# Optimization experiments

Hardware: AMD Instinct MI355X
Metric: run time of the kernel (lower is better)

The kernel has to match this reference:

```python
"""Hybrid interleaved decoder trunk (4 layers), post-LayerNorm with DeepNorm residual scaling.

Layer i uses token mixer (i mod 3): 0 = sliding-window GQA with learned attention sinks,
1 = LongNet-style dilated sliding-window attention (3 dilation groups merged by softmax
denominators), 2 = MoBA block-sparse attention with learned top-k block choice.
Every layer is followed by a dense SwiGLU FFN. Each sub-layer: x <- LN(alpha*x + f(x)).
All mixers are causal and use partial rotary (first quarter of each head dim, theta 5e5).

Inputs: x (BATCH, SEQ, D_MODEL) float32, positions (BATCH, SEQ) int32, weights below.
Output: (BATCH, SEQ, D_MODEL).
"""
import jax, jax.numpy as jnp
from jax import lax

D_MODEL = 1024
BATCH = 8
SEQ = 4096
DEPTH = 4

HEAD_DIM = 64
ROT_DIM = HEAD_DIM // 4
ROPE_THETA = 500000.0
N_MIXERS = 3
A_HEADS = D_MODEL // HEAD_DIM
A_KV_HEADS = 4
A_WINDOW = 128
WIN_BLK = 128
B_HEADS = D_MODEL // HEAD_DIM
B_GROUPS = ((128, 1), (512, 4), (2048, 16))
C_HEADS = D_MODEL // HEAD_DIM
MOBA_BLOCK = 256
MOBA_TOPK = 3
MOBA_QCHUNK = 16
D_FF = ((8 * D_MODEL + 3 * 256 - 1) // (3 * 256)) * 256
DN_ALPHA = (2 * DEPTH) ** 0.25
DN_BETA = (8 * DEPTH) ** -0.25
LN_EPS = 1e-5
NEG = -1e30


def layer_norm(x, g, b):
    xf = x.astype(jnp.float32)
    mu = xf.mean(-1, keepdims=True)
    var = jnp.square(xf - mu).mean(-1, keepdims=True)
    return ((xf - mu) * lax.rsqrt(var + LN_EPS) * g.astype(jnp.float32) + b.astype(jnp.float32)).astype(x.dtype)


def rope_tables(positions):
    inv = ROPE_THETA ** (-jnp.arange(0, ROT_DIM, 2, dtype=jnp.float32) / ROT_DIM)
    ang = positions.astype(jnp.float32)[..., None] * inv
    return jnp.cos(ang), jnp.sin(ang)


def apply_rope(x, cos, sin):
    xf = x.astype(jnp.float32)
    half = ROT_DIM // 2
    x1, x2 = xf[..., :half], xf[..., half:ROT_DIM]
    c, s = cos[:, :, None, :], sin[:, :, None, :]
    return jnp.concatenate([x1 * c - x2 * s, x2 * c + x1 * s, xf[..., ROT_DIM:]], axis=-1).astype(x.dtype)


def block_attention(q, k, v, blk, n_back, with_prev, sink=None):
    """Banded causal attention: query at local index t sees keys t-n_back..t.
    q: (B, L, Hq, dh); k, v: (B, L, Hkv, dh); L % blk == 0; n_back <= blk (with_prev)
    or n_back < blk (without). Optional per-head sink logit joins the softmax denominator.
    Returns o (B, L, Hq, dh) float32 and log-sum-exp (B, L, Hq) float32."""
    B, L, Hq, dh = q.shape
    Hkv = k.shape[2]
    G = Hq // Hkv
    nb = L // blk
    qb = q.astype(jnp.float32).reshape(B, nb, blk, Hkv, G, dh)
    kb = k.astype(jnp.float32).reshape(B, nb, blk, Hkv, dh)
    vb = v.astype(jnp.float32).reshape(B, nb, blk, Hkv, dh)
    if with_prev:
        shift = lambda t: jnp.pad(t, ((0, 0), (1, 0), (0, 0), (0, 0), (0, 0)))[:, :-1]
        kb = jnp.concatenate([shift(kb), kb], axis=2)
        vb = jnp.concatenate([shift(vb), vb], axis=2)
    off = blk if with_prev else 0
    nk = kb.shape[2]
    s = jnp.einsum('bnqhgd,bnkhd->bnhgqk', qb, kb) * (dh ** -0.5)
    diff = jnp.arange(blk)[:, None] + off - jnp.arange(nk)[None, :]
    ok = ((diff >= 0) & (diff <= n_back))[None]
    if with_prev:
        ok = ok & ((jnp.arange(nb)[:, None, None] > 0) | (jnp.arange(nk)[None, None, :] >= blk))
    s = jnp.where(ok[None, :, None, None], s, NEG)
    m = s.max(-1)
    if sink is not None:
        sk = sink.astype(jnp.float32).reshape(1, 1, Hkv, G, 1)
        m = jnp.maximum(m, sk)
    p = jnp.exp(s - m[..., None])
    l = p.sum(-1)
    if sink is not None:
        l = l + jnp.exp(sk - m)
    o = jnp.einsum('bnhgqk,bnkhd->bnqhgd', p, vb) / jnp.transpose(l, (0, 1, 4, 2, 3))[..., None]
    lse = jnp.transpose(m + jnp.log(l), (0, 1, 4, 2, 3)).reshape(B, L, Hq)
    return o.reshape(B, L, Hq, dh), lse


def mixer_a(x, w_qkv, b_qkv, sinks, w_o, b_o, cos, sin):
    """Sliding-window (128) grouped-query attention with per-head sinks."""
    B, S, _ = x.shape
    nq, nkv = A_HEADS * HEAD_DIM, A_KV_HEADS * HEAD_DIM
    qkv = x @ w_qkv + b_qkv
    q = apply_rope(qkv[..., :nq].reshape(B, S, A_HEADS, HEAD_DIM), cos, sin)
    k = apply_rope(qkv[..., nq:nq + nkv].reshape(B, S, A_KV_HEADS, HEAD_DIM), cos, sin)
    v = qkv[..., nq + nkv:].reshape(B, S, A_KV_HEADS, HEAD_DIM)
    o, _ = block_attention(q, k, v, WIN_BLK, A_WINDOW - 1, True, sinks)
    return o.reshape(B, S, nq).astype(x.dtype) @ w_o + b_o


def dilated_attention(q, k, v, window, dil):
    """Causal dilated window: query t sees t, t-dil, ..., t-window. Keys gathered by
    stride dil (phase decomposition t = j*dil + r), then a banded window of window//dil."""
    B, S, H, dh = q.shape
    span = dil * WIN_BLK
    S_pad = -(-S // span) * span
    L = S_pad // dil

    def to_phase(t):
        t = jnp.pad(t, ((0, 0), (0, S_pad - S), (0, 0), (0, 0)))
        return jnp.transpose(t.reshape(B, L, dil, H, dh), (0, 2, 1, 3, 4)).reshape(B * dil, L, H, dh)

    o, lse = block_attention(to_phase(q), to_phase(k), to_phase(v), WIN_BLK, window // dil, True)
    o = jnp.transpose(o.reshape(B, dil, L, H, dh), (0, 2, 1, 3, 4)).reshape(B, S_pad, H, dh)[:, :S]
    lse = jnp.transpose(lse.reshape(B, dil, L, H), (0, 2, 1, 3)).reshape(B, S_pad, H)[:, :S]
    return o, lse


def mixer_b(x, w_qkv, w_o, cos, sin):
    """LongNet mixture of dilations; group outputs merged by softmax denominators."""
    B, S, _ = x.shape
    qkv = (x @ w_qkv).reshape(B, S, len(B_GROUPS), 3, B_HEADS, HEAD_DIM)
    outs, lses = [], []
    for g, (window, dil) in enumerate(B_GROUPS):
        q = apply_rope(qkv[:, :, g, 0], cos, sin)
        k = apply_rope(qkv[:, :, g, 1], cos, sin)
        o, lse = dilated_attention(q, k, qkv[:, :, g, 2], window, dil)
        outs.append(o)
        lses.append(lse)
    w = jax.nn.softmax(jnp.stack(lses), axis=0)
    o = jnp.sum(w[..., None] * jnp.stack(outs), axis=0)
    return o.reshape(B, S, B_HEADS * HEAD_DIM).astype(x.dtype) @ w_o


def mixer_c(x, w_qkv, w_o, cos, sin):
    """MoBA: own block (causal) + top-k fully-past blocks chosen by q . mean(k_block)."""
    B, S, _ = x.shape
    H, dh = C_HEADS, HEAD_DIM
    qkv = (x @ w_qkv).reshape(B, S, 3, H, dh)
    q = apply_rope(qkv[:, :, 0], cos, sin)
    k = apply_rope(qkv[:, :, 1], cos, sin)
    v = qkv[:, :, 2]
    S_pad = -(-S // MOBA_BLOCK) * MOBA_BLOCK
    nblk = S_pad // MOBA_BLOCK
    pad = ((0, 0), (0, S_pad - S), (0, 0), (0, 0))
    q, k, v = jnp.pad(q, pad), jnp.pad(k, pad), jnp.pad(v, pad)
    o_self, lse_self = block_attention(q, k, v, MOBA_BLOCK, MOBA_BLOCK - 1, False)
    qf = q.astype(jnp.float32)
    kblk = k.reshape(B, nblk, MOBA_BLOCK, H, dh)
    vblk = v.reshape(B, nblk, MOBA_BLOCK, H, dh)
    kmean = kblk.astype(jnp.float32).mean(axis=2)
    gate = jnp.einsum('bshd,bnhd->bshn', qf, kmean)
    n_past = jnp.arange(S_pad) // MOBA_BLOCK
    gate = jnp.where((jnp.arange(nblk)[None, :] < n_past[:, None])[None, :, None, :], gate, NEG)
    topk = min(MOBA_TOPK, nblk)
    _, idx = lax.top_k(gate, topk)
    valid = jnp.arange(topk)[None, :] < n_past[:, None]
    kbt = jnp.transpose(kblk, (0, 3, 1, 2, 4))
    vbt = jnp.transpose(vblk, (0, 3, 1, 2, 4))
    nc = S_pad // MOBA_QCHUNK
    q_c = jnp.transpose(qf.reshape(B, nc, MOBA_QCHUNK, H, dh), (1, 0, 2, 3, 4))
    i_c = jnp.transpose(idx.reshape(B, nc, MOBA_QCHUNK, H, topk), (1, 0, 2, 3, 4))
    v_c = valid.reshape(nc, MOBA_QCHUNK, topk)
    bi = jnp.arange(B)[:, None, None, None]
    hi = jnp.arange(H)[None, None, :, None]
    scale = dh ** -0.5

    def chunk(args):
        qc, ic, vc = args
        kg = kbt[bi, hi, ic].astype(jnp.float32)
        vg = vbt[bi, hi, ic].astype(jnp.float32)
        s = jnp.einsum('bqhd,bqhjkd->bqhjk', qc, kg) * scale
        s = jnp.where(vc[None, :, None, :, None], s, NEG)
        m = s.max(axis=(-2, -1))
        p = jnp.exp(s - m[..., None, None])
        l = p.sum(axis=(-2, -1))
        o = jnp.einsum('bqhjk,bqhjkd->bqhd', p, vg) / l[..., None]
        return o, m + jnp.log(l)

    o_sel, lse_sel = lax.map(chunk, (q_c, i_c, v_c))
    o_sel = jnp.transpose(o_sel, (1, 0, 2, 3, 4)).reshape(B, S_pad, H, dh)
    lse_sel = jnp.transpose(lse_sel, (1, 0, 2, 3)).reshape(B, S_pad, H)
    m = jnp.maximum(lse_self, lse_sel)
    w1 = jnp.exp(lse_self - m)
    w2 = jnp.exp(lse_sel - m)
    o = (w1[..., None] * o_self + w2[..., None] * o_sel) / (w1 + w2)[..., None]
    return o[:, :S].reshape(B, S, H * dh).astype(x.dtype) @ w_o


def swiglu(x, w_gate_up, w_down):
    gu = x @ w_gate_up
    gate, up = gu[..., :D_FF], gu[..., D_FF:]
    return (jax.nn.silu(gate) * up) @ w_down


def setup_inputs(seed: int = 0) -> dict:
    key = jax.random.key(seed)
    ks = jax.random.split(key, 16)
    n_a = (DEPTH + 2) // 3
    n_b = (DEPTH + 1) // 3
    n_c = DEPTH // 3
    D = D_MODEL
    a_cols = (A_HEADS + 2 * A_KV_HEADS) * HEAD_DIM
    b_cols = len(B_GROUPS) * 3 * B_HEADS * HEAD_DIM
    c_cols = 3 * C_HEADS * HEAD_DIM
    nrm = lambda k, shape, fan_in, s=1.0: jax.random.normal(k, shape, jnp.float32) * (fan_in ** -0.5) * s
    return {
        "x": jax.random.normal(ks[0], (BATCH, SEQ, D), jnp.float32),
        "positions": jnp.broadcast_to(jnp.arange(SEQ, dtype=jnp.int32), (BATCH, SEQ)),
        "ln_g": 1.0 + 0.02 * jax.random.normal(ks[1], (DEPTH, 2, D), jnp.float32),
        "ln_b": 0.02 * jax.random.normal(ks[2], (DEPTH, 2, D), jnp.float32),
        "a_w_qkv": nrm(ks[3], (n_a, D, a_cols), D),
        "a_b_qkv": 0.02 * jax.random.normal(ks[4], (n_a, a_cols), jnp.float32),
        "a_sinks": 0.5 * jax.random.normal(ks[5], (n_a, A_HEADS), jnp.float32),
        "a_w_o": nrm(ks[6], (n_a, A_HEADS * HEAD_DIM, D), A_HEADS * HEAD_DIM, DN_BETA),
        "a_b_o": 0.02 * jax.random.normal(ks[7], (n_a, D), jnp.float32),
        "b_w_qkv": nrm(ks[8], (n_b, D, b_cols), D),
        "b_w_o": nrm(ks[9], (n_b, B_HEADS * HEAD_DIM, D), B_HEADS * HEAD_DIM, DN_BETA),
        "c_w_qkv": nrm(ks[10], (n_c, D, c_cols), D),
        "c_w_o": nrm(ks[11], (n_c, C_HEADS * HEAD_DIM, D), C_HEADS * HEAD_DIM, DN_BETA),
        "w_gate_up": nrm(ks[12], (DEPTH, D, 2 * D_FF), D),
        "w_down": nrm(ks[13], (DEPTH, D_FF, D), D_FF, DN_BETA),
    }


def reference(x, positions, ln_g, ln_b, a_w_qkv, a_b_qkv, a_sinks, a_w_o, a_b_o,
              b_w_qkv, b_w_o, c_w_qkv, c_w_o, w_gate_up, w_down):
    cos, sin = rope_tables(positions)
    for i in range(DEPTH):
        kind, j = i % N_MIXERS, i // N_MIXERS
        if kind == 0:
            h = mixer_a(x, a_w_qkv[j], a_b_qkv[j], a_sinks[j], a_w_o[j], a_b_o[j], cos, sin)
        elif kind == 1:
            h = mixer_b(x, b_w_qkv[j], b_w_o[j], cos, sin)
        else:
            h = mixer_c(x, c_w_qkv[j], c_w_o[j], cos, sin)
        x = layer_norm(DN_ALPHA * x + h, ln_g[i, 0], ln_b[i, 0])
        x = layer_norm(DN_ALPHA * x + swiglu(x, w_gate_up[i], w_down[i]), ln_g[i, 1], ln_b[i, 1])
    return x
```

## Files before the change

kernel.hip:

```cpp
#include <hip/hip_runtime.h>
#include <hip/hip_cooperative_groups.h>
#include <cstdio>
#include <cstdint>
namespace cg = cooperative_groups;

#define LAS __attribute__((address_space(3)))
typedef unsigned short bf16_t;
typedef short bf16x8 __attribute__((ext_vector_type(8)));
typedef float f32x4 __attribute__((ext_vector_type(4)));
typedef float f32x2 __attribute__((ext_vector_type(2)));
typedef float f32x16 __attribute__((ext_vector_type(16)));
typedef unsigned u32x4 __attribute__((ext_vector_type(4)));
typedef unsigned u32x2 __attribute__((ext_vector_type(2)));
typedef short s16x4 __attribute__((ext_vector_type(4)));
typedef __bf16 bf16x2_t __attribute__((ext_vector_type(2)));

#ifndef MK_MULTI
#define MK_MULTI 0
#endif

constexpr int BATCH = 8, SEQ = 4096, DM = 1024, MTOK = BATCH * SEQ, DFF = 2816, HD = 64, DEPTH = 4;
constexpr float DN_ALPHA = 1.6817928305074290861f;
constexpr float LN_EPS = 1e-5f;
constexpr float LOG2E = 1.4426950408889634f;
// ... 185 lines not shown
#pragma unroll
        for (int ab = 0; ab < 4; ++ab) {
            const int ai = ab >> 1, m0 = (ab & 1) * 2;
            f32x4 xr[2][2][2];
            if (xres) {
#pragma unroll
                for (int mm = 0; mm < 2; ++mm) { const size_t off = (size_t)(u.pm * BM + ai * HALF + wr * 64 + (m0 + mm) * 16 + fr) * DM + col0;
#pragma unroll
                    for (int bj = 0; bj < 2; ++bj)
#pragma unroll
                        for (int n = 0; n < 2; ++n) xr[mm][bj][n] = *(const f32x4*)(xres + off + bj * HALF + 4 * n); }
            } else {
                u32x4 xh[2][2], xl8[2];
#pragma unroll
                for (int mm = 0; mm < 2; ++mm) { const size_t off = (size_t)(u.pm * BM + ai * HALF + wr * 64 + (m0 + mm) * 16 + fr) * DM + col0;
#pragma unroll
                    for (int bj = 0; bj < 2; ++bj) xh[mm][bj] = *(const u32x4*)(xn + off + bj * HALF);
                    xl8[mm] = rd_lo ? *(const u32x4*)(xlo + (((size_t)(u.pm * 4 + u.pn) * 8 + ai * 4 + (m0 + mm)) * 512 + (wid * 64 + lane)) * 8) : (u32x4){0u, 0u, 0u, 0u}; }
#pragma unroll
                for (int mm = 0; mm < 2; ++mm)
#pragma unroll
                    for (int bj = 0; bj < 2; ++bj)
#pragma unroll
                        for (int n = 0; n < 2; ++n)
#pragma unroll
                            for (int i = 0; i < 2; ++i) { const unsigned h = xh[mm][bj][2 * n + i];
                                const f32x2 lr = i ? __builtin_amdgcn_cvt_pk_f32_bf8((int)xl8[mm][bj * 2 + n], true) : __builtin_amdgcn_cvt_pk_f32_bf8((int)xl8[mm][bj * 2 + n], false);
                                xr[mm][bj][n][2 * i] = __uint_as_float(h << 16) + lr[0] * (1.0f / 4096.0f); xr[mm][bj][n][2 * i + 1] = __uint_as_float(h & 0xffff0000u) + lr[1] * (1.0f / 4096.0f); }
            }
#pragma unroll
            for (int mm = 0; mm < 2; ++mm) { const int m = m0 + mm;
#pragma unroll
                for (int bj = 0; bj < 2; ++bj)
#pragma unroll
                    for (int n = 0; n < 2; ++n) acc[ai][bj][m][n] += xr[mm][bj][n] * DN_ALPHA;
                asm volatile("" : "+v"(acc[ai][0][m][0]), "+v"(acc[ai][0][m][1]), "+v"(acc[ai][1][m][0]), "+v"(acc[ai][1][m][1])); }
            asm volatile("" ::: "memory");
        }
        st.run(acc, u, wr, wc, fr, fq, lds, wid, lane);
        f32x4 gv[2][2], bt[2][2];
#pragma unroll
        for (int bj = 0; bj < 2; ++bj)
#pragma unroll
            for (int n = 0; n < 2; ++n) { gv[bj][n] = *(const f32x4*)(gamma + col0 + bj * HALF + 4 * n); bt[bj][n] = *(const f32x4*)(beta + col0 + bj * HALF + 4 * n); }
#pragma unroll
        for (int ai = 0; ai < 2; ++ai)
#pragma unroll
            for (int m = 0; m < 4; ++m) { const int r = ai * HALF + wr * 64 + m * 16 + fr; const f32x2 sr = S[r]; const size_t off = (size_t)(u.pm * BM + r) * DM + col0; u32x4 wl8;
#pragma unroll
                for (int bj = 0; bj < 2; ++bj) {
                    const f32x4 y0 = (acc[ai][bj][m][0] - sr.x) * sr.y * gv[bj][0] + bt[bj][0], y1 = (acc[ai][bj][m][1] - sr.x) * sr.y * gv[bj][1] + bt[bj][1];
                    if (out) { *(f32x4*)(out + off + bj * HALF) = y0; *(f32x4*)(out + off + bj * HALF + 4) = y1; }
                    u32x4 w; w.x = cvtpk(y0[0], y0[1]); w.y = cvtpk(y0[2], y0[3]); w.z = cvtpk(y1[0], y1[1]); w.w = cvtpk(y1[2], y1[3]);
                    *(u32x4*)(xn + off + bj * HALF) = w;
                    { int d0 = __builtin_amdgcn_cvt_pk_bf8_f32((y0[0] - __uint_as_float(w.x << 16)) * 4096.0f, (y0[1] - __uint_as_float(w.x & 0xffff0000u)) * 4096.0f, 0, false);
                      d0 = __builtin_amdgcn_cvt_pk_bf8_f32((y0[2] - __uint_as_float(w.y << 16)) * 4096.0f, (y0[3] - __uint_as_float(w.y & 0xffff0000u)) * 4096.0f, d0, true);
                      int d1 = __builtin_amdgcn_cvt_pk_bf8_f32((y1[0] - __uint_as_float(w.z << 16)) * 4096.0f, (y1[1] - __uint_as_float(w.z & 0xffff0000u)) * 4096.0f, 0, false);
                      d1 = __builtin_amdgcn_cvt_pk_bf8_f32((y1[2] - __uint_as_float(w.w << 16)) * 4096.0f, (y1[3] - __uint_as_float(w.w & 0xffff0000u)) * 4096.0f, d1, true);
                      wl8[bj * 2] = (unsigned)d0; wl8[bj * 2 + 1] = (unsigned)d1; }
                    }
                if (wr_lo) *(u32x4*)(xlo + (((size_t)(u.pm * 4 + u.pn) * 8 + ai * 4 + m) * 512 + (wid * 64 + lane)) * 8) = wl8; }
        asm volatile("s_waitcnt lgkmcnt(0)" ::: "memory"); __builtin_amdgcn_s_barrier(); asm volatile("" ::: "memory");
    }
};
struct OneRound {
    StaticOrder S; int round;
    __device__ bool next(int i, Unit& u) const { return (i == 0) && S.next(round, u); }
};

template <class Epi, class Sched, bool ALIGN_EPI = false, bool SP2 = false>
__device__ __forceinline__ void gemm_phase(LAS unsigned char* lds, const Gemm g, const Sched& S, const Epi& E) {
    int tid_ = threadIdx.x; asm volatile("" : "+v"(tid_));
    const int tid = tid_, wid = __builtin_amdgcn_readfirstlane(tid >> 6), lane = tid & 63, wr = wid >> 2, wc = wid & 3, fr = lane & 15, fq = lane >> 4;
    const bf16_t* gA_ = g.A; const bf16_t* gB_ = g.Bt; asm volatile("" : "+s"(gA_), "+s"(gB_));
    const int K = g.K, nt = K / BK;
    unsigned voffA[2], voffB[2];
#pragma unroll
    for (int i = 0; i < 2; ++i) { int R, C; stage_rc(tid * 16 + i * 8192, R, C); const int Rb = Epi::PERM ? ((R & ~31) + perm32(R & 31)) : R;
        voffA[i] = (unsigned)(R * K + C) * 2u; voffB[i] = (unsigned)(Rb * K + C) * 2u; }
    const size_t kstep = (size_t)(BK * 2);
    const size_t hstep = (size_t)HALF * K * 2;
    const size_t tstep = 2 * hstep;
    const unsigned ldsw = (unsigned)wid * 1024u;
    const int aoff = lds_byte(wr * 64 + fr, fq * 8), boff = lds_byte(wc * 32 + fr, fq * 8);
#define PG8_SA(b, h) (((b) * 2 + (h)) * HTB)
#define PG8_SB(b, h) ((4 + (b) * 2 + (h)) * HTB)
#define PG8_STAGE(bufoff, gbase, voff) do { _Pragma("unroll") for (int _i = 0; _i < 2; ++_i) \
        __builtin_amdgcn_global_load_lds((const unsigned*)((const char*)(gbase) + (voff)[_i]), (LAS unsigned*)(lds + (bufoff) + ldsw + _i * 8192), 16, 0, 0); } while (0)
#define PG8_LDA(dst, b, h) do { _Pragma("unroll") for (int m = 0; m < 4; ++m) _Pragma("unroll") for (int k = 0; k < 2; ++k) dst[m][k] = *(const LAS bf16x8*)(lds + PG8_SA(b, h) + aoff + m * 2048 + k * 1024); } while (0)
#define PG8_LDB(dst, b, h) do { _Pragma("unroll") for (int n = 0; n < 2; ++n) _Pragma("unroll") for (int k = 0; k < 2; ++k) dst[n][k] = *(const LAS bf16x8*)(lds + PG8_SB(b, h) + boff + n * 2048 + k * 1024); } while (0)
#define PG8_MMA(ai, bj, At, Bt) do { __builtin_amdgcn_s_setprio(1); _Pragma("unroll") for (int m = 0; m < 4; ++m) _Pragma("unroll") for (int n = 0; n < 2; ++n) _Pragma("unroll") for (int k = 0; k < 2; ++k) \
        acc[ai][bj][m][n] = __builtin_amdgcn_mfma_f32_16x16x32_bf16(Bt[n][k], At[m][k], acc[ai][bj][m][n], 0, 0, 0); __builtin_amdgcn_s_setprio(0); } while (0)
#define PG8_WAIT_V(n) asm volatile("s_waitcnt vmcnt(" #n ")" ::: "memory")
#define PG8_WAIT_L(n) asm volatile("s_waitcnt lgkmcnt(" #n ")" ::: "memory")
#define PG8_BAR __builtin_amdgcn_s_barrier()
#define PG8_SCHED __builtin_amdgcn_sched_barrier(0)
    Unit cur, nxt; int ui = 0;
    if (!S.next(0, cur)) return;
    f32x4 acc[2][2][4][2];
#pragma unroll
    for (int a = 0; a < 2; ++a)
#pragma unroll
        for (int b = 0; b < 2; ++b)
#pragma unroll
            for (int m = 0; m < 4; ++m)
#pragma unroll
                for (int n = 0; n < 2; ++n) acc[a][b][m][n] = (f32x4){0.f, 0.f, 0.f, 0.f};
// ... 183 lines not shown
        if (t + 1 < tb) tile_s(RR_KB(t + 1), qr, b0, b1);
        tile_finish<MODE>(a0, a1, RR_VP(t), st, wsf, r32, hi, 64 * t, qi, RR_FULL(t), past, bit);
        if (++t >= tb) break;
        if (t + 1 < tb) tile_s(RR_KB(t + 1), qr, a0, a1);
        tile_finish<MODE>(b0, b1, RR_VP(t), st, wsf, r32, hi, 64 * t, qi, RR_FULL(t), past, bit);
        if (++t >= tb) break;
    }
#undef RR_KB
#undef RR_VP
#undef RR_FULL
}
template <int MODE>
__device__ __forceinline__ void epilogue(LAS unsigned char* lds, State& st, int wid, int lane, bf16_t* Ow, long ostride, int q0w, float sink2, float* lse_w, long lse_stride, int grp) {
    const int r32 = lane & 31, hi = lane >> 5;
    LAS float* wsf = (LAS float*)(lds + WSF) + wid * 128;
    float lsum = xhalf_sum(st.lsum);
    if constexpr (MODE == 0) lsum += __builtin_amdgcn_exp2f(sink2 - st.mref);
    if (hi == 0) { wsf[r32] = __builtin_amdgcn_rcpf(lsum); wsf[32 + r32] = st.mref + __builtin_amdgcn_logf(lsum); }
    asm volatile("s_waitcnt lgkmcnt(0)" ::: "memory");
    LAS bf16_t* stg = (LAS bf16_t*)(lds + OST) + wid * 2048;
#pragma unroll
    for (int r = 0; r < 16; ++r) {
        const int orow = crow(r, hi); const float il = wsf[orow];
        stg[orow * 64 + r32] = (bf16_t)(cvtpk(st.o0[r] * il, 0.f) & 0xffffu);
        stg[orow * 64 + 32 + r32] = (bf16_t)(cvtpk(st.o1[r] * il, 0.f) & 0xffffu);
    }
    asm volatile("s_waitcnt lgkmcnt(0)" ::: "memory");
#pragma unroll
    for (int i = 0; i < 4; ++i) {
        const int row = i * 8 + (lane >> 3), ch = lane & 7;
        u32x4 v = *(const LAS u32x4*)(stg + row * 64 + ch * 8);
        bf16_t* op = Ow + (long)(q0w + row) * ostride + ch * 8;
        if constexpr (MODE == 1) {
            float* lp = lse_w + (long)(q0w + row) * lse_stride;
            const float lb = wsf[32 + row];
            if (grp > 0) {
                const float la = *lp; const u32x4 ov = *(const u32x4*)op;
                const float L = fmaxf(la, lb), wa = __builtin_amdgcn_exp2f(la - L), wb = __builtin_amdgcn_exp2f(lb - L), inv = __builtin_amdgcn_rcpf(wa + wb);
                const float ca = wa * inv, cb = wb * inv;
#pragma unroll
                for (int j = 0; j < 4; ++j) {
                    const float a_lo = __uint_as_float(ov[j] << 16), a_hi = __uint_as_float(ov[j] & 0xffff0000u);
                    const float b_lo = __uint_as_float(v[j] << 16), b_hi = __uint_as_float(v[j] & 0xffff0000u);
                    v[j] = cvtpk(ca * a_lo + cb * b_lo, ca * a_hi + cb * b_hi);
                }
                if (ch == 0) *lp = L + __builtin_amdgcn_logf(wa + wb);
            } else if (ch == 0) *lp = lb;
        }
        *(u32x4*)op = v;
    }
    asm volatile("s_waitcnt lgkmcnt(0)" ::: "memory");
}

__device__ __forceinline__ void moba_unit(LAS unsigned char* lds, const bf16_t* Qw, const bf16_t* Kp, const bf16_t* Vp, bf16_t* Ow, int q0w, int blk_i, const float* km_bh) {
    int tid_ = threadIdx.x; asm volatile("" : "+v"(tid_));
    const int tid = tid_, lane = tid & 63, r32 = lane & 31, hi = lane >> 5;
    const int wid = __builtin_amdgcn_readfirstlane(tid >> 6);
    const int lkey = tid >> 3, lch = tid & 7;
    constexpr long kstride = 3072, qstride = 3072;
    const int t_hi = 4 * blk_i + 4;
    const bf16_t* kg = Kp + (long)lkey * kstride + lch * 8;
    const bf16_t* vg = Vp + (long)lkey * kstride + lch * 8;
    u32x4 kreg4[4], vreg4[4];
#pragma unroll
    for (int s_ = 0; s_ < 4; ++s_) { kreg4[s_] = *(const u32x4*)(kg + (long)(64 * s_) * kstride); vreg4[s_] = *(const u32x4*)(vg + (long)(64 * s_) * kstride); }
    bf16x8 qr[4];
    { const bf16_t* qp = Qw + (long)(q0w + r32) * qstride + hi * 8;
#pragma unroll
      for (int d0 = 0; d0 < 4; ++d0) qr[d0] = *(const bf16x8*)(qp + d0 * 16); }
    const int qi = q0w + r32;
    unsigned sel = 0u;
    {
        LAS float* km = (LAS float*)(lds + KM);
        { const int n = tid >> 5, d2 = (tid & 31) * 2; const f32x2 v = *(const f32x2*)(km_bh + (long)n * 1024 + d2); *(LAS f32x2*)(km + n * 64 + d2) = v; }
        __syncthreads();
        float v0 = -INFINITY, v1 = -INFINITY, v2 = -INFINITY; int i0 = 0, i1 = 0, i2 = 0;
        for (int n = 0; n < blk_i; ++n) {
            float s = 0.f;
#pragma unroll
            for (int d0 = 0; d0 < 4; ++d0) {
                const f32x4 ka = *(const LAS f32x4*)(km + n * 64 + d0 * 16 + hi * 8), kb = *(const LAS f32x4*)(km + n * 64 + d0 * 16 + hi * 8 + 4);
#pragma unroll
                for (int j = 0; j < 4; ++j) { s += bf2f((unsigned short)qr[d0][j]) * ka[j]; s += bf2f((unsigned short)qr[d0][4 + j]) * kb[j]; }
            }
            s = xhalf_sum(s);
            if (s > v0) { v2 = v1; i2 = i1; v1 = v0; i1 = i0; v0 = s; i0 = n; }
            else if (s > v1) { v2 = v1; i2 = i1; v1 = s; i1 = n; }
            else if (s > v2) { v2 = s; i2 = n; }
        }
        sel = (blk_i >= 1 ? (1u << i0) : 0u) | (blk_i >= 2 ? (1u << i1) : 0u) | (blk_i >= 3 ? (1u << i2) : 0u);
    }
    const unsigned kw = lch * KCH + lkey * 16, vw = (lch >> 2) * 4096 + lkey * 64 + (lch & 3) * 16;
    State st; st.mref = 0.f; st.lsum = 0.f;
#pragma unroll
    for (int r = 0; r < 16; ++r) { st.o0[r] = 0.f; st.o1[r] = 0.f; }
    LAS float* wsf = (LAS float*)(lds + WSF) + wid * 128;
    const int kro = hi * KCH + r32 * 16;
    const int vro = ((lane >> 4) & 1) * 32 + (lane & 3) * 8 + (4 * hi + ((lane & 15) >> 2)) * 64;
    for (int jb = 0; jb <= blk_i; ++jb) {
#pragma unroll
        for (int s_ = 0; s_ < 4; ++s_) { *(LAS u32x4*)(lds + KOFF + s_ * KSLOT + kw) = kreg4[s_]; *(LAS u32x4*)(lds + VOFF_B + s_ * 8192 + vw) = vreg4[s_]; }
        __syncthreads();
        if (jb < blk_i) {
#pragma unroll
            for (int s_ = 0; s_ < 4; ++s_) { kreg4[s_] = *(const u32x4*)(kg + (long)(64 * (4 * (jb + 1) + s_)) * kstride); vreg4[s_] = *(const u32x4*)(vg + (long)(64 * (4 * (jb + 1) + s_)) * kstride); }
        }
        const bool past = jb < blk_i;
        bool bit = true, need_blk = true, full_blk = false;
        if (past) { bit = (sel >> jb) & 1u; need_blk = __any(bit); full_blk = !__any(!bit); }
        if (need_blk) {
            const int tb = past ? 4 * jb + 4 : ((q0w + 31) >> 6) + 1;
            run_range<2, true>(lds, 4 * jb, tb, 4 * jb, kro, vro, qr, st, wsf, r32, hi, q0w, qi, past, bit, full_blk);
        }
        __syncthreads();
    }
    epilogue<2>(lds, st, wid, lane, Ow, DM, q0w, 0.f, nullptr, 0, 0);
}

template <int MODE>
__device__ __forceinline__ void banded_phase(LAS unsigned char* lds, int vc, const bf16_t* QKV, bf16_t* OB, float* LSE, const float* sinks, int pass) {
    constexpr int NT = (MODE == 0) ? 3 : 6, NB = (MODE == 0) ? 127 : 128;
    int tid_ = threadIdx.x; asm volatile("" : "+v"(tid_));
    const int tid = tid_, lane = tid & 63, r32 = lane & 31, hi = lane >> 5;
    const int wid = __builtin_amdgcn_readfirstlane(tid >> 6);
    const int lkey = tid >> 3, lch = tid & 7;
    const int dil = (MODE == 0) ? 1 : ((pass == 0) ? 1 : (pass == 1) ? 4 : 16);
    const long ld = (MODE == 0) ? 1536 : 3072;
    const long kstride = (long)dil * ld;
    const unsigned kw = lch * KCH + lkey * 16, vw = (lch >> 2) * 4096 + lkey * 64 + (lch & 3) * 16;
    const int kro = hi * KCH + r32 * 16;
    const int vro = ((lane >> 4) & 1) * 32 + (lane & 3) * 8 + (4 * hi + ((lane & 15) >> 2)) * 64;
    LAS float* wsf = (LAS float*)(lds + WSF) + wid * 128;
    u32x4 kreg[NT], vreg[NT]; bf16x8 qn[4];
#define UNIT_DECODE(k) \
    const int u_ = vc * 8 + (k); const int b_ = u_ >> 8; \
    int hq_, hkv_, r_, q0_, thi_; \
    if (MODE == 0) { const int kvh = (u_ >> 6) & 3, qt = u_ & 63; hq_ = 4 * kvh + (wid >> 1); hkv_ = kvh; r_ = 0; q0_ = 64 * qt + 32 * (wid & 1); thi_ = qt + 1; } \
    else { const int xx = u_ & 15; hq_ = (u_ >> 4) & 15; hkv_ = hq_; r_ = xx % dil; const int jt = xx / dil; q0_ = 256 * jt + 32 * wid; thi_ = 4 * jt + 4; } \
    const bf16_t* base_ = QKV + ((size_t)b_ * SEQ + r_) * ld;
#define UNIT_LOAD(k) do { UNIT_DECODE(k) \
    const bf16_t* kg_ = base_ + 1024 + hkv_ * 64 + (long)lkey * kstride + lch * 8; const bf16_t* vg_ = kg_ + ((MODE == 0) ? 256 : 1024); \
    _Pragma("unroll") for (int s_ = 0; s_ < NT; ++s_) { int t_ = thi_ - NT + s_; t_ = t_ < 0 ? 0 : t_; kreg[s_] = *(const u32x4*)(kg_ + (long)(64 * t_) * kstride); vreg[s_] = *(const u32x4*)(vg_ + (long)(64 * t_) * kstride); } \
    const bf16_t* qp_ = base_ + hq_ * 64 + (long)(q0_ + r32) * kstride + hi * 8; \
    _Pragma("unroll") for (int d0 = 0; d0 < 4; ++d0) qn[d0] = *(const bf16x8*)(qp_ + d0 * 16); } while (0)
    UNIT_LOAD(0);
    for (int k = 0; k < 8; ++k) {
#pragma unroll
        for (int s_ = 0; s_ < NT; ++s_) { *(LAS u32x4*)(lds + KOFF + s_ * KSLOT + kw) = kreg[s_]; *(LAS u32x4*)(lds + VOFF_B + s_ * 8192 + vw) = vreg[s_]; }
        bf16x8 qr[4];
#pragma unroll
        for (int d0 = 0; d0 < 4; ++d0) qr[d0] = qn[d0];
        __syncthreads();
        if (k + 1 < 8) UNIT_LOAD(k + 1);
        UNIT_DECODE(k)
        const int qi = q0_ + r32, tlo = (thi_ - NT) < 0 ? 0 : (thi_ - NT);
        State st; st.mref = 0.f; st.lsum = 0.f;
#pragma unroll
        for (int r = 0; r < 16; ++r) { st.o0[r] = 0.f; st.o1[r] = 0.f; }
        {
            int ta = (q0_ - NB) >> 6; ta = ta < tlo ? tlo : ta;
            int tb = ((q0_ + 31) >> 6) + 1; tb = tb > thi_ ? thi_ : tb;
            run_range<MODE, MODE == 0>(lds, ta, tb, thi_ - NT, kro, vro, qr, st, wsf, r32, hi, q0_, qi, false, true, false);
        }
        float sink2 = 0.f; if (MODE == 0) sink2 = sinks[hq_] * LOG2E;
        epilogue<MODE>(lds, st, wid, lane, OB + ((size_t)b_ * SEQ + r_) * DM + hq_ * 64, (long)dil * DM, q0_, sink2, LSE + ((size_t)b_ * SEQ + r_) * 16 + hq_, (long)dil * 16, pass);
        __syncthreads();
    }
#undef UNIT_LOAD
#undef UNIT_DECODE
// ... 143 lines not shown
#define RUN() (ph >= lo && ph < hi)
#define SEAM() do { if (ph + 1 < hi) { if (ph == 0) { grid.sync(); xbar = xcd_barrier_post(BARW, (volatile LAS unsigned*)(lds + MISC_OFF)); } else xcd_barrier(xbar); } } while (0)

    if (RUN()) {
        LTID();
        LAS float* scr = (LAS float*)(lds + wave * 16384);
        constexpr int NITEMS = (int)(W_TOTAL / 2048);
        for (int it = gw; it < NITEMS; it += NGW) {
            int r = it;
            if (transpose_family(r, (const float*)args.in[4], Wb + W_AQKV, 2, DM, 1536, false, scr, lane, 1)) continue;
            if (transpose_family(r, (const float*)args.in[7], Wb + W_AO, 2, DM, DM, false, scr, lane)) continue;
            if (transpose_family(r, (const float*)args.in[9], Wb + W_BQKV, 1, DM, 9216, false, scr, lane, 2)) continue;
            if (transpose_family(r, (const float*)args.in[10], Wb + W_BO, 1, DM, DM, false, scr, lane)) continue;
            if (transpose_family(r, (const float*)args.in[11], Wb + W_CQKV, 1, DM, 3072, false, scr, lane, 2)) continue;
            if (transpose_family(r, (const float*)args.in[12], Wb + W_CO, 1, DM, DM, false, scr, lane)) continue;
            if (transpose_family(r, (const float*)args.in[13], Wb + W_GU, 4, DM, 2 * DFF, true, scr, lane)) continue;
            transpose_family(r, (const float*)args.in[14], Wb + W_DN, 4, DFF, DM, false, scr, lane);
        }
        for (int m = gw; m < MTOK; m += NGW) {
            const f32x4* xr = (const f32x4*)(x_in + (size_t)m * DM) + lane; u32x2* o8 = (u32x2*)(XN + (size_t)m * DM) + lane;
#pragma unroll
            for (int j = 0; j < 4; ++j) { const f32x4 v = xr[64 * j]; u32x2 w; w.x = cvtpk(v[0], v[1]); w.y = cvtpk(v[2], v[3]); o8[64 * j] = w; }
        }
        for (int e = vcu * 512 + tid; e < 8 * 128 * 64; e += G * 512) CNT[e] = 0u;
        for (int e = vcu * 512 + tid; e < 2 * 1536; e += G * 512) {
            const int c = e % 1536, l = c & 63; const int oc = (c < 1280 && l < 16) ? (c - l + rope_perm32(l)) : c;
            BIASP[e] = ((const float*)args.in[5])[e - c + oc];
        }
        for (int e = vcu * 512 + tid; e < MTOK * 8; e += G * 512) {
            const int m = e >> 3, j = e & 7;
            const float inv = (j == 0) ? 1.0f : (j == 1) ? 0.1939227432012558f : (j == 2) ? 0.03760603070259094f : (j == 3) ? 0.007292664609849453f : (j == 4) ? 0.0014142135623842478f
                            : (j == 5) ? 0.00027424818836152554f : (j == 6) ? 5.3182957344688475e-05f : 1.0313385246263351e-05f;
            const float ang = (float)positions[m] * inv;
            float c, s; sincos_tab(ang, c, s);
            ROPE[(size_t)m * 16 + j] = c; ROPE[(size_t)m * 16 + 8 + j] = s;
        }
        SEAM();
    }
    ++ph;

    for (int layer = 0; layer < DEPTH; ++layer) {
        const int kind = layer % 3, jj = layer / 3;
        const int npass = (kind == 1) ? 3 : 1;
        const int ncol = (kind == 0) ? 1536 : 3072;
        for (int pass = 0; pass < npass; ++pass) {
            if (RUN()) {
                const bf16_t* Wq = (kind == 0) ? Wb + W_AQKV + (size_t)jj * DM * 1536 : (kind == 1) ? Wb + W_BQKV + (size_t)pass * 3072 * DM : Wb + W_CQKV;
                pg8::Gemm g{XN, Wq, MTOK, ncol, DM}; pg8::StaticOrder S; S.init(MTOK, ncol, G, bx);
                pg8::EpiQKV E{QKV, ncol, (kind == 0) ? BIASP + (size_t)jj * 1536 : nullptr, (kind == 0) ? 1280 : 2048, 1024, ROPE};
                pg8::gemm_phase<pg8::EpiQKV, pg8::StaticOrder, true, true>(lds, g, S, E);
                SEAM();
            }
            ++ph;
            if (kind == 2) {
                if (RUN()) {
                    LTID();
                    for (int it = gw; it < BATCH * 16 * 16; it += NGW) {
                        const int b = it >> 8, n = (it >> 4) & 15, h = it & 15;
                        const bf16_t* kp = QKV + ((size_t)b * SEQ + 256 * n + (lane >> 3)) * 3072 + 1024 + h * 64 + (lane & 7) * 8;
                        float s[8];
#pragma unroll
                        for (int j = 0; j < 8; ++j) s[j] = 0.f;
                        for (int i = 0; i < 32; ++i) { const u32x4 v = *(const u32x4*)(kp + (size_t)(8 * i) * 3072);
#pragma unroll
                            for (int j = 0; j < 4; ++j) { s[2 * j] += __uint_as_float(v[j] << 16); s[2 * j + 1] += __uint_as_float(v[j] & 0xffff0000u); } }
#pragma unroll
                        for (int j = 0; j < 8; ++j) { s[j] += shflx(s[j], 8, lane); s[j] += shflx(s[j], 16, lane); s[j] += shflx(s[j], 32, lane); }
                        if (lane < 8) { float* kmp = KMEAN + (size_t)it * 64 + lane * 8;
#pragma unroll
                            for (int j = 0; j < 8; ++j) kmp[j] = s[j] * (1.0f / 256.0f); }
                    }
                    SEAM();
                }
                ++ph;
            }
            if (RUN()) {
                                for (int vc = vcu; vc < 256; vc += G) {
                    if (kind == 0) att::banded_phase<0>(lds, vc, QKV, OB, LSE, (const float*)args.in[6] + jj * 16, 0);
                    else if (kind == 1) att::banded_phase<1>(lds, vc, QKV, OB, LSE, nullptr, pass);
                    else {
                        for (int k = 0; k < 8; ++k) {
                            const int bh = vc >> 1, set = vc & 1, b = bh >> 4, h = bh & 15;
                            const int s_ = set + 2 * (k >> 1), i = (k & 1) ? 15 - s_ : s_;
                            const bf16_t* base = QKV + (size_t)b * SEQ * 3072 + h * 64;
                            att::moba_unit(lds, base, base + 1024, base + 2048, OB + (size_t)b * SEQ * DM + h * 64, 256 * i + 32 * wave, i, KMEAN + ((size_t)b * 256 + h) * 64);
                        }
                    }
                }
                SEAM();
            }
            ++ph;
        }
        for (int sub = 0; sub < 2; ++sub) {
            if (sub == 1) {
                if (RUN()) {
                    pg8::Gemm g{XN, Wb + W_GU + (size_t)layer * DM * 2 * DFF, MTOK, 2 * DFF, DM}; pg8::StaticOrder S; S.init(MTOK, 2 * DFF, G, bx);
                    pg8::EpiSwiGLU E{HB};
                    pg8::gemm_phase<pg8::EpiSwiGLU, pg8::StaticOrder, true, true>(lds, g, S, E);
                    SEAM();
                }
                ++ph;
            }
            if (RUN()) {
                const bf16_t* Wo = (kind == 0) ? Wb + W_AO + (size_t)jj * DM * DM : (kind == 1) ? Wb + W_BO : Wb + W_CO;
                const bf16_t* Wd = Wb + W_DN + (size_t)layer * DM * DFF;
                const float* bias = (sub == 0 && kind == 0) ? (const float*)args.in[8] + (size_t)jj * DM : nullptr;
                const float* xres = (layer == 0 && sub == 0) ? x_in : nullptr;
                float* outp = (layer == DEPTH - 1 && sub == 1) ? out : nullptr;
                const float* gp = ln_g + (size_t)(layer * 2 + sub) * DM; const float* bp = ln_b + (size_t)(layer * 2 + sub) * DM;
                pg8::Gemm g{sub == 0 ? OB : HB, sub == 0 ? Wo : Wd, MTOK, DM, sub == 0 ? DM : DFF};
                {
                    pg8::PanelStats st{XBUF, CNT + (size_t)(layer * 2 + sub) * 128 * 64};
                    pg8::EpiLN E{xres, outp, XN, XLO, bias, gp, bp, st, 1, (outp == nullptr) ? 1 : 0};
                    pg8::StaticOrder S; S.init(MTOK, DM, G, bx);
                    pg8::gemm_phase<pg8::EpiLN, pg8::StaticOrder, true, true>(lds, g, S, E);
                }
                SEAM();
            }
            ++ph;
        }
    }
#undef RUN
#undef SEAM
}

constexpr int NPHASE = 1 + 5 + 9 + 6 + 5;

extern "C" void kernel_launch(void* const* d_in, const int* in_sizes, int n_in, void* d_out, int out_size, void* d_ws, size_t ws_size, hipStream_t stream) {
    static int grid = 0;
    if (grid == 0) {
        if (n_in != 15 || out_size != MTOK * DM || ws_size < WS_END) { fprintf(stderr, "kernel_launch: unexpected shapes (n_in %d out %d ws %zu)\n", n_in, out_size, ws_size); grid = -1; return; }
        int dev = 0, cus = 0, per_cu = 0;
        (void)hipGetDevice(&dev); (void)hipDeviceGetAttribute(&cus, hipDeviceAttributeMultiprocessorCount, dev);
        if (hipFuncSetAttribute((const void*)mega, hipFuncAttributeMaxDynamicSharedMemorySize, LDS_BYTES) != hipSuccess) { fprintf(stderr, "kernel_launch: hipFuncSetAttribute failed\n"); grid = -1; return; }
        if (hipOccupancyMaxActiveBlocksPerMultiprocessor(&per_cu, (const void*)mega, 512, LDS_BYTES) != hipSuccess || per_cu < 1) { fprintf(stderr, "kernel_launch: occupancy query says %d\n", per_cu); per_cu = 1; }
        (void)hipGetLastError();
        grid = cus * per_cu;
        if (grid > 256) grid = 256;
    }
    if (grid < 0) return;
    Args a{};
    for (int i = 0; i < 15; ++i) a.in[i] = d_in[i];
    a.out = (float*)d_out; a.ws = (unsigned char*)d_ws;
#if MK_MULTI
    for (int p = 0; p < NPHASE; ++p) { a.ph_lo = p; a.ph_hi = p + 1; hipLaunchKernelGGL(mega, dim3(grid), dim3(512), LDS_BYTES, stream, a); }
#else
    a.ph_lo = 0; a.ph_hi = NPHASE;
    void* kargs[] = {&a};
    hipError_t e = hipLaunchCooperativeKernel((const void*)mega, dim3(grid), dim3(512), kargs, LDS_BYTES, stream);
    if (e != hipSuccess) fprintf(stderr, "cooperative launch failed: %s (grid %d)\n", hipGetErrorString(e), grid);
#endif
}
```

Measured before the change: 4.665 ms.

## Fuse MoBA key-block mean into attention phase and skip dead bf16 store

Removes the separate key-mean phase, along with its grid-wide barrier, that wrote block means to global memory. Each MoBA work unit now computes the 16 block means for its (batch, head) directly into LDS and then processes its 8 query blocks in one fused loop, prefetching the next block's K/V and Q registers across iterations. This cuts one phase and its sync, at the cost of recomputing the means redundantly across the two sets that share a head. Separately, the LN epilogue skips the bf16 normalized-activation store on the final output pass, where it is not needed.

```diff
diff --git a/kernel.hip b/kernel.hip
--- a/kernel.hip
+++ b/kernel.hip
@@ -261,7 +261,7 @@
                     const f32x4 y0 = (acc[ai][bj][m][0] - sr.x) * sr.y * gv[bj][0] + bt[bj][0], y1 = (acc[ai][bj][m][1] - sr.x) * sr.y * gv[bj][1] + bt[bj][1];
                     if (out) { *(f32x4*)(out + off + bj * HALF) = y0; *(f32x4*)(out + off + bj * HALF + 4) = y1; }
                     u32x4 w; w.x = cvtpk(y0[0], y0[1]); w.y = cvtpk(y0[2], y0[3]); w.z = cvtpk(y1[0], y1[1]); w.w = cvtpk(y1[2], y1[3]);
-                    *(u32x4*)(xn + off + bj * HALF) = w;
+                    if (!out) *(u32x4*)(xn + off + bj * HALF) = w;
                     { int d0 = __builtin_amdgcn_cvt_pk_bf8_f32((y0[0] - __uint_as_float(w.x << 16)) * 4096.0f, (y0[1] - __uint_as_float(w.x & 0xffff0000u)) * 4096.0f, 0, false);
                       d0 = __builtin_amdgcn_cvt_pk_bf8_f32((y0[2] - __uint_as_float(w.y << 16)) * 4096.0f, (y0[3] - __uint_as_float(w.y & 0xffff0000u)) * 4096.0f, d0, true);
                       int d1 = __builtin_amdgcn_cvt_pk_bf8_f32((y1[0] - __uint_as_float(w.z << 16)) * 4096.0f, (y1[1] - __uint_as_float(w.z & 0xffff0000u)) * 4096.0f, 0, false);
@@ -551,69 +551,100 @@
     asm volatile("s_waitcnt lgkmcnt(0)" ::: "memory");
 }
 
-__device__ __forceinline__ void moba_unit(LAS unsigned char* lds, const bf16_t* Qw, const bf16_t* Kp, const bf16_t* Vp, bf16_t* Ow, int q0w, int blk_i, const float* km_bh) {
+__device__ __forceinline__ void moba_phase(LAS unsigned char* lds, int vc, const bf16_t* QKV, bf16_t* OB) {
     int tid_ = threadIdx.x; asm volatile("" : "+v"(tid_));
     const int tid = tid_, lane = tid & 63, r32 = lane & 31, hi = lane >> 5;
     const int wid = __builtin_amdgcn_readfirstlane(tid >> 6);
     const int lkey = tid >> 3, lch = tid & 7;
     constexpr long kstride = 3072, qstride = 3072;
-    const int t_hi = 4 * blk_i + 4;
-    const bf16_t* kg = Kp + (long)lkey * kstride + lch * 8;
-    const bf16_t* vg = Vp + (long)lkey * kstride + lch * 8;
-    u32x4 kreg4[4], vreg4[4];
+    const int bh = vc >> 1, set = vc & 1, b = bh >> 4, h = bh & 15;
+    const bf16_t* base = QKV + (size_t)b * SEQ * 3072 + h * 64;
+    bf16_t* Ob = OB + (size_t)b * SEQ * DM + h * 64;
+    const bf16_t* kg = base + 1024 + (long)lkey * kstride + lch * 8;
+    const bf16_t* vg = base + 2048 + (long)lkey * kstride + lch * 8;
+    LAS float* km = (LAS float*)(lds + KM);
+    for (int nb = 0; nb < 2; ++nb) {
+        const int n = 2 * wid + nb;
+        const bf16_t* kp = base + 1024 + (size_t)(256 * n + (lane >> 3)) * 3072 + (lane & 7) * 8;
+        float sm[8];
+#pragma unroll
+        for (int j = 0; j < 8; ++j) sm[j] = 0.f;
+        for (int i = 0; i < 32; ++i) { const u32x4 v = *(const u32x4*)(kp + (size_t)(8 * i) * 3072);
+#pragma unroll
+            for (int j = 0; j < 4; ++j) { sm[2 * j] += __uint_as_float(v[j] << 16); sm[2 * j + 1] += __uint_as_float(v[j] & 0xffff0000u); } }
+#pragma unroll
+        for (int j = 0; j < 8; ++j) { sm[j] += shflx(sm[j], 8, lane); sm[j] += shflx(sm[j], 16, lane); sm[j] += shflx(sm[j], 32, lane); }
+        if (lane < 8) {
+#pragma unroll
+            for (int j = 0; j < 8; ++j) km[n * 64 + lane * 8 + j] = sm[j] * (1.0f / 256.0f); }
+    }
+#define MOBA_I(k) ((((k) & 1) ? 15 - (set + 2 * ((k) >> 1)) : (set + 2 * ((k) >> 1))))
+    u32x4 kreg4[4], vreg4[4]; bf16x8 qr[4];
 #pragma unroll
     for (int s_ = 0; s_ < 4; ++s_) { kreg4[s_] = *(const u32x4*)(kg + (long)(64 * s_) * kstride); vreg4[s_] = *(const u32x4*)(vg + (long)(64 * s_) * kstride); }
-    bf16x8 qr[4];
-    { const bf16_t* qp = Qw + (long)(q0w + r32) * qstride + hi * 8;
+    { const bf16_t* qp = base + (long)(256 * MOBA_I(0) + 32 * wid + r32) * qstride + hi * 8;
 #pragma unroll
       for (int d0 = 0; d0 < 4; ++d0) qr[d0] = *(const bf16x8*)(qp + d0 * 16); }
-    const int qi = q0w + r32;
-    unsigned sel = 0u;
-    {
-        LAS float* km = (LAS float*)(lds + KM);
-        { const int n = tid >> 5, d2 = (tid & 31) * 2; const f32x2 v = *(const f32x2*)(km_bh + (long)n * 1024 + d2); *(LAS f32x2*)(km + n * 64 + d2) = v; }
-        __syncthreads();
-        float v0 = -INFINITY, v1 = -INFINITY, v2 = -INFINITY; int i0 = 0, i1 = 0, i2 = 0;
-        for (int n = 0; n < blk_i; ++n) {
-            float s = 0.f;
-#pragma unroll
-            for (int d0 = 0; d0 < 4; ++d0) {
-                const f32x4 ka = *(const LAS f32x4*)(km + n * 64 + d0 * 16 + hi * 8), kb = *(const LAS f32x4*)(km + n * 64 + d0 * 16 + hi * 8 + 4);
-#pragma unroll
-                for (int j = 0; j < 4; ++j) { s += bf2f((unsigned short)qr[d0][j]) * ka[j]; s += bf2f((unsigned short)qr[d0][4 + j]) * kb[j]; }
-            }
-            s = xhalf_sum(s);
-            if (s > v0) { v2 = v1; i2 = i1; v1 = v0; i1 = i0; v0 = s; i0 = n; }
-            else if (s > v1) { v2 = v1; i2 = i1; v1 = s; i1 = n; }
-            else if (s > v2) { v2 = s; i2 = n; }
-        }
-        sel = (blk_i >= 1 ? (1u << i0) : 0u) | (blk_i >= 2 ? (1u << i1) : 0u) | (blk_i >= 3 ? (1u << i2) : 0u);
-    }
-    const unsigned kw = lch * KCH + lkey * 16, vw = (lch >> 2) * 4096 + lkey * 64 + (lch & 3) * 16;
-    State st; st.mref = 0.f; st.lsum = 0.f;
-#pragma unroll
-    for (int r = 0; r < 16; ++r) { st.o0[r] = 0.f; st.o1[r] = 0.f; }
-    LAS float* wsf = (LAS float*)(lds + WSF) + wid * 128;
-    const int kro = hi * KCH + r32 * 16;
-    const int vro = ((lane >> 4) & 1) * 32 + (lane & 3) * 8 + (4 * hi + ((lane & 15) >> 2)) * 64;
-    for (int jb = 0; jb <= blk_i; ++jb) {
-#pragma unroll
-        for (int s_ = 0; s_ < 4; ++s_) { *(LAS u32x4*)(lds + KOFF + s_ * KSLOT + kw) = kreg4[s_]; *(LAS u32x4*)(lds + VOFF_B + s_ * 8192 + vw) = vreg4[s_]; }
-        __syncthreads();
-        if (jb < blk_i) {
-#pragma unroll
-            for (int s_ = 0; s_ < 4; ++s_) { kreg4[s_] = *(const u32x4*)(kg + (long)(64 * (4 * (jb + 1) + s_)) * kstride); vreg4[s_] = *(const u32x4*)(vg + (long)(64 * (4 * (jb + 1) + s_)) * kstride); }
-        }
-        const bool past = jb < blk_i;
-        bool bit = true, need_blk = true, full_blk = false;
-        if (past) { bit = (sel >> jb) & 1u; need_blk = __any(bit); full_blk = !__any(!bit); }
-        if (need_blk) {
-            const int tb = past ? 4 * jb + 4 : ((q0w + 31) >> 6) + 1;
-            run_range<2, true>(lds, 4 * jb, tb, 4 * jb, kro, vro, qr, st, wsf, r32, hi, q0w, qi, past, bit, full_blk);
-        }
-        __syncthreads();
-    }
-    epilogue<2>(lds, st, wid, lane, Ow, DM, q0w, 0.f, nullptr, 0, 0);
+    __syncthreads();
+    for (int k = 0; k < 8; ++k) {
+        int t2_ = threadIdx.x; asm volatile("" : "+v"(t2_));
+        const int tid = t2_, lane = tid & 63, r32 = lane & 31, hi = lane >> 5, lkey = tid >> 3, lch = tid & 7;
+        const bf16_t* kg = base + 1024 + (long)lkey * kstride + lch * 8;
+        const bf16_t* vg = base + 2048 + (long)lkey * kstride + lch * 8;
+        const unsigned kw = lch * KCH + lkey * 16, vw = (lch >> 2) * 4096 + lkey * 64 + (lch & 3) * 16;
+        LAS float* wsf = (LAS float*)(lds + WSF) + wid * 128;
+        const int kro = hi * KCH + r32 * 16;
+        const int vro = ((lane >> 4) & 1) * 32 + (lane & 3) * 8 + (4 * hi + ((lane & 15) >> 2)) * 64;
+        const int blk_i = MOBA_I(k), q0w = 256 * blk_i + 32 * wid, qi = q0w + r32;
+        unsigned sel = 0u;
+        {
+            float v0 = -INFINITY, v1 = -INFINITY, v2 = -INFINITY; int i0 = 0, i1 = 0, i2 = 0;
+            for (int n = 0; n < blk_i; ++n) {
+                float sg = 0.f;
+#pragma unroll
+                for (int d0 = 0; d0 < 4; ++d0) {
+                    const f32x4 ka = *(const LAS f32x4*)(km + n * 64 + d0 * 16 + hi * 8), kb = *(const LAS f32x4*)(km + n * 64 + d0 * 16 + hi * 8 + 4);
+#pragma unroll
+                    for (int j = 0; j < 4; ++j) { sg += bf2f((unsigned short)qr[d0][j]) * ka[j]; sg += bf2f((unsigned short)qr[d0][4 + j]) * kb[j]; }
+                }
+                sg = xhalf_sum(sg);
+                if (sg > v0) { v2 = v1; i2 = i1; v1 = v0; i1 = i0; v0 = sg; i0 = n; }
+                else if (sg > v1) { v2 = v1; i2 = i1; v1 = sg; i1 = n; }
+                else if (sg > v2) { v2 = sg; i2 = n; }
+            }
+            sel = (blk_i >= 1 ? (1u << i0) : 0u) | (blk_i >= 2 ? (1u << i1) : 0u) | (blk_i >= 3 ? (1u << i2) : 0u);
+        }
+        State st; st.mref = 0.f; st.lsum = 0.f;
+#pragma unroll
+        for (int r = 0; r < 16; ++r) { st.o0[r] = 0.f; st.o1[r] = 0.f; }
+        for (int jb = 0; jb <= blk_i; ++jb) {
+#pragma unroll
+            for (int s_ = 0; s_ < 4; ++s_) { *(LAS u32x4*)(lds + KOFF + s_ * KSLOT + kw) = kreg4[s_]; *(LAS u32x4*)(lds + VOFF_B + s_ * 8192 + vw) = vreg4[s_]; }
+            __syncthreads();
+            if (jb < blk_i) {
+#pragma unroll
+                for (int s_ = 0; s_ < 4; ++s_) { kreg4[s_] = *(const u32x4*)(kg + (long)(64 * (4 * (jb + 1) + s_)) * kstride); vreg4[s_] = *(const u32x4*)(vg + (long)(64 * (4 * (jb + 1) + s_)) * kstride); }
+            } else if (k + 1 < 8) {
+#pragma unroll
+                for (int s_ = 0; s_ < 4; ++s_) { kreg4[s_] = *(const u32x4*)(kg + (long)(64 * s_) * kstride); vreg4[s_] = *(const u32x4*)(vg + (long)(64 * s_) * kstride); }
+            }
+            const bool past = jb < blk_i;
+            bool bit = true, need_blk = true, full_blk = false;
+            if (past) { bit = (sel >> jb) & 1u; need_blk = __any(bit); full_blk = !__any(!bit); }
+            if (need_blk) {
+                const int tb = past ? 4 * jb + 4 : ((q0w + 31) >> 6) + 1;
+                run_range<2, true>(lds, 4 * jb, tb, 4 * jb, kro, vro, qr, st, wsf, r32, hi, q0w, qi, past, bit, full_blk);
+            }
+            __syncthreads();
+        }
+        if (k + 1 < 8) {
+            const bf16_t* qp = base + (long)(256 * MOBA_I(k + 1) + 32 * wid + r32) * qstride + hi * 8;
+#pragma unroll
+            for (int d0 = 0; d0 < 4; ++d0) qr[d0] = *(const bf16x8*)(qp + d0 * 16);
+        }
+        epilogue<2>(lds, st, wid, lane, Ob, DM, q0w, 0.f, nullptr, 0, 0);
+    }
+#undef MOBA_I
 }
 
 template <int MODE>
@@ -863,39 +894,12 @@
                 SEAM();
             }
             ++ph;
-            if (kind == 2) {
-                if (RUN()) {
-                    LTID();
-                    for (int it = gw; it < BATCH * 16 * 16; it += NGW) {
-                        const int b = it >> 8, n = (it >> 4) & 15, h = it & 15;
-                        const bf16_t* kp = QKV + ((size_t)b * SEQ + 256 * n + (lane >> 3)) * 3072 + 1024 + h * 64 + (lane & 7) * 8;
-                        float s[8];
-#pragma unroll
-                        for (int j = 0; j < 8; ++j) s[j] = 0.f;
-                        for (int i = 0; i < 32; ++i) { const u32x4 v = *(const u32x4*)(kp + (size_t)(8 * i) * 3072);
-#pragma unroll
-                            for (int j = 0; j < 4; ++j) { s[2 * j] += __uint_as_float(v[j] << 16); s[2 * j + 1] += __uint_as_float(v[j] & 0xffff0000u); } }
-#pragma unroll
-                        for (int j = 0; j < 8; ++j) { s[j] += shflx(s[j], 8, lane); s[j] += shflx(s[j], 16, lane); s[j] += shflx(s[j], 32, lane); }
-                        if (lane < 8) { float* kmp = KMEAN + (size_t)it * 64 + lane * 8;
-#pragma unroll
-                            for (int j = 0; j < 8; ++j) kmp[j] = s[j] * (1.0f / 256.0f); }
-                    }
-                    SEAM();
-                }
-                ++ph;
-            }
             if (RUN()) {
                                 for (int vc = vcu; vc < 256; vc += G) {
                     if (kind == 0) att::banded_phase<0>(lds, vc, QKV, OB, LSE, (const float*)args.in[6] + jj * 16, 0);
                     else if (kind == 1) att::banded_phase<1>(lds, vc, QKV, OB, LSE, nullptr, pass);
                     else {
-                        for (int k = 0; k < 8; ++k) {
-                            const int bh = vc >> 1, set = vc & 1, b = bh >> 4, h = bh & 15;
-                            const int s_ = set + 2 * (k >> 1), i = (k & 1) ? 15 - s_ : s_;
-                            const bf16_t* base = QKV + (size_t)b * SEQ * 3072 + h * 64;
-                            att::moba_unit(lds, base, base + 1024, base + 2048, OB + (size_t)b * SEQ * DM + h * 64, 256 * i + 32 * wave, i, KMEAN + ((size_t)b * 256 + h) * 64);
-                        }
+                        att::moba_phase(lds, vc, QKV, OB);
                     }
                 }
                 SEAM();
@@ -935,7 +939,7 @@
 #undef SEAM
 }
 
-constexpr int NPHASE = 1 + 5 + 9 + 6 + 5;
+constexpr int NPHASE = 1 + 5 + 9 + 5 + 5;
 
 extern "C" void kernel_launch(void* const* d_in, const int* in_sizes, int n_in, void* d_out, int out_size, void* d_ws, size_t ws_size, hipStream_t stream) {
     static int grid = 0;
```

Result: no change. 4.630 ms (-0.7%).
